# Optimization experiments

Hardware: AMD Instinct MI355X
Metric: run time of the kernel (lower is better)

## Reference

```python
import math
import jax, jax.numpy as jnp
from jax import lax
import numpy as np

D_MODEL = 1024
BATCH = 8
SEQ = 8192
DEPTH = 4
DEC_BATCH = 4
DEC_SEQ = 4096

D_GROUP = 512
N_MIXERS = 3
D_MIX = N_MIXERS * D_GROUP
D_FF = 2816
EPS = 1e-6
CONV_W = 4
CONV_LEFT = CONV_W // 2
CONV_RIGHT = CONV_W - 1 - CONV_LEFT
LRU_BLOCKS = 8
LRU_BLOCK = D_GROUP // LRU_BLOCKS
LRU_C = 8.0
SSD_HEADS = 8
SSD_HEAD_DIM = D_GROUP // SSD_HEADS
SSD_STATE = 64
SSD_GROUPS = 2
SSD_HPG = SSD_HEADS // SSD_GROUPS
SSD_CHUNK = 128
SSD_XBC = D_GROUP + 2 * SSD_GROUPS * SSD_STATE
RET_HEADS = 4
RET_HEAD_DIM = D_GROUP // RET_HEADS
RET_CHUNK = 128
ROPE_BASE = 10000.0
PROJ_SIZES = (D_GROUP, D_GROUP, D_GROUP, SSD_XBC, 2 * SSD_HEADS, D_GROUP, D_GROUP, D_GROUP, D_GROUP)
D_PROJ = 7 * D_GROUP + SSD_XBC + 2 * SSD_HEADS


def _rmsnorm(x, w):
    xf = x.astype(jnp.float32)
    xf = xf * lax.rsqrt(jnp.mean(xf * xf, axis=-1, keepdims=True) + EPS)
    return (xf * w.astype(jnp.float32)).astype(x.dtype)


def _swiglu(x, w_gu, w_down):
    g, u = jnp.split(x @ w_gu, 2, axis=-1)
    return (jax.nn.silu(g) * u) @ w_down


def _centred_dwconv(x, w, b):
    s = x.shape[1]
    xp = jnp.pad(x, ((0, 0), (CONV_LEFT, CONV_RIGHT), (0, 0)))
    out = b
    for tap in range(CONV_W):
        out = out + xp[:, tap:tap + s] * w[tap]
    return out


def _linear_scan(a, b, reverse):
    def combine(e1, e2):
        a1, b1 = e1
        a2, b2 = e2
        return a1 * a2, a2 * b1 + b2
    return lax.associative_scan(combine, (a, b), reverse=reverse, axis=1)[1]


def _rglru_group(xb, gate, conv_w, conv_b, w_a, b_a, w_i, b_i, lam):
    f32 = jnp.float32
    bsz, s, _ = xb.shape
    xc = _centred_dwconv(xb, conv_w, conv_b).astype(f32)
    xblk = xc.reshape(bsz, s, LRU_BLOCKS, LRU_BLOCK)
    h_sum = jnp.zeros_like(xc)
    for d, rev in ((0, False), (1, True)):
        r = jax.nn.sigmoid(jnp.einsum('bsni,nij->bsnj', xblk, w_a[d].astype(f32)).reshape(bsz, s, D_GROUP) + b_a[d].astype(f32))
        i = jax.nn.sigmoid(jnp.einsum('bsni,nij->bsnj', xblk, w_i[d].astype(f32)).reshape(bsz, s, D_GROUP) + b_i[d].astype(f32))
        log_a = -LRU_C * r * jax.nn.softplus(-lam[d].astype(f32))
        u = jnp.sqrt(-jnp.expm1(2.0 * log_a)) * (i * xc)
        h_sum = h_sum + _linear_scan(jnp.exp(log_a), u, rev)
    return h_sum * jax.nn.gelu(gate.astype(f32))


def _ssd_chunked(x, dt, a, bm, cm):
    bsz, s, h, p = x.shape
    L = SSD_CHUNK
    nc = s // L
    x = x.reshape(bsz, nc, L, SSD_GROUPS, SSD_HPG, p)
    dt = dt.reshape(bsz, nc, L, SSD_GROUPS, SSD_HPG)
    bm = bm.reshape(bsz, nc, L, SSD_GROUPS, SSD_STATE)
    cm = cm.reshape(bsz, nc, L, SSD_GROUPS, SSD_STATE)
    acum = jnp.cumsum(dt * a.reshape(SSD_GROUPS, SSD_HPG), axis=2)
    acum_t = jnp.moveaxis(acum, 2, -1)
    dt_t = jnp.moveaxis(dt, 2, -1)
    tril = jnp.tril(jnp.ones((L, L), dtype=bool))
    seg = acum_t[..., :, None] - acum_t[..., None, :]
    decay = jnp.exp(jnp.where(tril, seg, -jnp.inf))
    cb = jnp.einsum('bcign,bcjgn->bcgij', cm, bm)
    w = cb[:, :, :, None] * decay * dt_t[..., None, :]
    y_diag = jnp.einsum('bcgkij,bcjgkp->bcigkp', w, x)
    decay_states = jnp.exp(acum_t[..., -1:] - acum_t) * dt_t
    states = jnp.einsum('bcgkl,bclgn,bclgkp->bcgkpn', decay_states, bm, x)
    chunk_decay = jnp.exp(acum_t[..., -1])

    def step(carry, inp):
        st, ad = inp
        return carry * ad[..., None, None] + st, carry

    init = jnp.zeros((bsz, SSD_GROUPS, SSD_HPG, p, SSD_STATE), x.dtype)
    _, prev = lax.scan(step, init, (jnp.moveaxis(states, 1, 0), jnp.moveaxis(chunk_decay, 1, 0)))
    prev = jnp.moveaxis(prev, 0, 1)
    y_off = jnp.einsum('bclgn,bcgkpn,bcgkl->bclgkp', cm, prev, jnp.exp(acum_t))
    return (y_diag + y_off).reshape(bsz, s, h, p)


def _ssd_group(z, xbc, dt_raw, conv_w, conv_b, dt_bias, a_log, d_skip, norm_w):
    f32 = jnp.float32
    bsz, s, _ = xbc.shape
    nbc = SSD_GROUPS * SSD_STATE
    xbc = jax.nn.silu(_centred_dwconv(xbc, conv_w, conv_b).astype(f32))
    xs = xbc[..., :D_GROUP].reshape(bsz, s, SSD_HEADS, SSD_HEAD_DIM)
    bm = xbc[..., D_GROUP:D_GROUP + nbc].reshape(bsz, s, SSD_GROUPS, SSD_STATE)
    cm = xbc[..., D_GROUP + nbc:].reshape(bsz, s, SSD_GROUPS, SSD_STATE)
    dt = jax.nn.softplus(dt_raw.astype(f32).reshape(bsz, s, 2, SSD_HEADS) + dt_bias.astype(f32))
    a = -jnp.exp(a_log.astype(f32))
    flip = lambda t: jnp.flip(t, axis=1)
    y_f = _ssd_chunked(xs, dt[:, :, 0], a[0], bm, cm)
    y_b = flip(_ssd_chunked(flip(xs), flip(dt[:, :, 1]), a[1], flip(bm), flip(cm)))
    y = (y_f + y_b + d_skip.astype(f32)[:, None] * xs).reshape(bsz, s, D_GROUP)
    y = y * jax.nn.silu(z.astype(f32))
    y = y * lax.rsqrt(jnp.mean(y * y, axis=-1, keepdims=True) + EPS)
    return y * norm_w.astype(f32)


def _rope(t):
    s, d = t.shape[1], t.shape[-1]
    inv_freq = 1.0 / (ROPE_BASE ** (jnp.arange(0, d, 2, dtype=jnp.float32) / d))
    ang = jnp.arange(s, dtype=jnp.float32)[:, None] * inv_freq[None, :]
    cos = jnp.cos(ang)[None, :, None, :]
    sin = jnp.sin(ang)[None, :, None, :]
    t1, t2 = jnp.split(t, 2, axis=-1)
    return jnp.concatenate([t1 * cos - t2 * sin, t1 * sin + t2 * cos], axis=-1)


def _retention_group(q, k, v, g, norm_w):
    f32 = jnp.float32
    bsz, s, _ = q.shape
    L = RET_CHUNK
    nc = s // L
    shp = (bsz, s, RET_HEADS, RET_HEAD_DIM)
    cshp = (bsz, nc, L, RET_HEADS, RET_HEAD_DIM)
    q = _rope(q.astype(f32).reshape(shp)).reshape(cshp)
    k = (_rope(k.astype(f32).reshape(shp)) * RET_HEAD_DIM ** -0.5).reshape(cshp)
    v = v.astype(f32).reshape(cshp)
    log_gamma = jnp.log1p(-jnp.exp2(-5.0 - jnp.arange(RET_HEADS, dtype=f32)))
    pos = jnp.arange(L, dtype=f32)
    d_intra = jnp.exp(log_gamma[:, None, None] * jnp.abs(pos[:, None] - pos[None, :]))
    scores = jnp.einsum('bcihd,bcjhd->bchij', q, k) * d_intra
    y = jnp.einsum('bchij,bcjhe->bcihe', scores, v)
    kv_f = jnp.einsum('bclhd,bclhe,hl->bchde', k, v, jnp.exp(log_gamma[:, None] * (L - 1.0 - pos)[None]))
    kv_b = jnp.einsum('bclhd,bclhe,hl->bchde', k, v, jnp.exp(log_gamma[:, None] * pos[None]))
    cdec = jnp.exp(log_gamma * L)[:, None, None]

    def step(carry, kv):
        return carry * cdec + kv, carry

    init = jnp.zeros((bsz, RET_HEADS, RET_HEAD_DIM, RET_HEAD_DIM), f32)
    _, r_f = lax.scan(step, init, jnp.moveaxis(kv_f, 1, 0))
    _, r_b = lax.scan(step, init, jnp.moveaxis(kv_b, 1, 0), reverse=True)
    r_f = jnp.moveaxis(r_f, 0, 1)
    r_b = jnp.moveaxis(r_b, 0, 1)
    y = y + jnp.einsum('bclhd,bchde,hl->bclhe', q, r_f, jnp.exp(log_gamma[:, None] * (pos + 1.0)[None]))
    y = y + jnp.einsum('bclhd,bchde,hl->bclhe', q, r_b, jnp.exp(log_gamma[:, None] * (L - pos)[None]))
    y = y.reshape(shp)
    mu = jnp.mean(y, axis=-1, keepdims=True)
    var = jnp.mean(jnp.square(y - mu), axis=-1, keepdims=True)
    y = ((y - mu) * lax.rsqrt(var + EPS)).reshape(bsz, s, D_GROUP) * norm_w.astype(f32)
    return y * jax.nn.silu(g.astype(f32))


def _mixer(xn, l, p):
    offsets = [int(o) for o in np.cumsum(PROJ_SIZES)[:-1]]
    (lru_x, lru_gate, ssd_z, ssd_xbc, ssd_dt, ret_q, ret_k, ret_v, ret_g) = jnp.split(xn @ p['w_in'][l], offsets, axis=-1)
    y_lru = _rglru_group(lru_x, lru_gate, p['lru_conv_w'][l], p['lru_conv_b'][l], p['lru_w_a'][l], p['lru_b_a'][l], p['lru_w_i'][l], p['lru_b_i'][l], p['lru_lam'][l])
    y_ssd = _ssd_group(ssd_z, ssd_xbc, ssd_dt, p['ssd_conv_w'][l], p['ssd_conv_b'][l], p['ssd_dt_bias'][l], p['ssd_a_log'][l], p['ssd_d'][l], p['ssd_norm'][l])
    y_ret = _retention_group(ret_q, ret_k, ret_v, ret_g, p['ret_norm'][l])
    y = jnp.concatenate([y_lru, y_ssd, y_ret], axis=-1).astype(xn.dtype)
    return y @ p['w_out'][l]


def _trunk(x, p):
    for l in range(DEPTH):
        x = x + 0.5 * _swiglu(_rmsnorm(x, p['ffn1_norm'][l]), p['ffn1_w_gu'][l], p['ffn1_w_down'][l])
        x = x + _mixer(_rmsnorm(x, p['mix_norm'][l]), l, p)
        x = x + 0.5 * _swiglu(_rmsnorm(x, p['ffn2_norm'][l]), p['ffn2_w_gu'][l], p['ffn2_w_down'][l])
    return _rmsnorm(x, p['final_norm'])


def setup_inputs(seed: int = 0) -> dict:
    key = jax.random.key(seed)
    ks = jax.random.split(key, 26)
    f32 = jnp.float32

    def nrm(k, shape, scale):
        return jax.random.normal(k, shape, f32) * scale

    def gain(k, shape):
        return 1.0 + 0.02 * jax.random.normal(k, shape, f32)

    u = jax.random.uniform(ks[13], (DEPTH, 2, D_GROUP), f32, 0.9, 0.999)
    a0 = u ** (1.0 / LRU_C)
    dt0 = jnp.exp(jax.random.uniform(ks[16], (DEPTH, 2, SSD_HEADS), f32, math.log(1e-3), math.log(1e-1)))
    return {
        'x_prompt': jax.random.normal(ks[0], (BATCH, SEQ, D_MODEL), f32),
        'x_sample': jax.random.normal(ks[1], (DEC_BATCH, DEC_SEQ, D_MODEL), f32),
        'ffn1_norm': gain(ks[2], (DEPTH, D_MODEL)),
        'ffn1_w_gu': nrm(ks[3], (DEPTH, D_MODEL, 2 * D_FF), D_MODEL ** -0.5),
        'ffn1_w_down': nrm(ks[4], (DEPTH, D_FF, D_MODEL), D_FF ** -0.5),
        'mix_norm': gain(ks[5], (DEPTH, D_MODEL)),
        'w_in': nrm(ks[6], (DEPTH, D_MODEL, D_PROJ), D_MODEL ** -0.5),
        'lru_conv_w': nrm(ks[7], (DEPTH, CONV_W, D_GROUP), CONV_W ** -0.5),
        'lru_conv_b': nrm(ks[8], (DEPTH, D_GROUP), 0.02),
        'lru_w_a': nrm(ks[9], (DEPTH, 2, LRU_BLOCKS, LRU_BLOCK, LRU_BLOCK), LRU_BLOCK ** -0.5),
        'lru_b_a': nrm(ks[10], (DEPTH, 2, D_GROUP), 0.02),
        'lru_w_i': nrm(ks[11], (DEPTH, 2, LRU_BLOCKS, LRU_BLOCK, LRU_BLOCK), LRU_BLOCK ** -0.5),
        'lru_b_i': nrm(ks[12], (DEPTH, 2, D_GROUP), 0.02),
        'lru_lam': jnp.log(a0) - jnp.log1p(-a0),
        'ssd_conv_w': nrm(ks[14], (DEPTH, CONV_W, SSD_XBC), CONV_W ** -0.5),
        'ssd_conv_b': nrm(ks[15], (DEPTH, SSD_XBC), 0.02),
        'ssd_dt_bias': dt0 + jnp.log(-jnp.expm1(-dt0)),
        'ssd_a_log': jnp.log(jax.random.uniform(ks[17], (DEPTH, 2, SSD_HEADS), f32, 1.0, 16.0)),
        'ssd_d': gain(ks[18], (DEPTH, SSD_HEADS)),
# ... rest of the reference not shown
```

## Files before the change

kernel.hip:

```cpp
#include <hip/hip_runtime.h>
#include <hip/hip_cooperative_groups.h>
#include <cstdio>
#include <cstdint>
namespace cg = cooperative_groups;
namespace pg8 {
#define PG8_LAS __attribute__((address_space(3)))
typedef unsigned short bf16_t;
typedef short bf16x8 __attribute__((ext_vector_type(8)));
typedef float f32x4 __attribute__((ext_vector_type(4)));
typedef unsigned u32x4 __attribute__((ext_vector_type(4)));
constexpr int BM = 256, BK = 64, HALF = 128, HTB = HALF * BK * 2  , STAGE_BYTES = 8 * HTB, NXCD = 8, WGM = 8;

__host__ __device__ __forceinline__ int lds_byte(int r, int c) { const int st = (r >> 4) * 2 + (c >> 5), rr = r & 15, cc = c & 31, ob = rr * 64 + cc * 2; return st * 1024 + (ob ^ (((ob >> 9) & 1) << 5)); }
__host__ __device__ __forceinline__ void stage_rc(int b, int& R, int& C) { const int st = b / 1024, sb = b % 1024, swz = sb ^ (((sb >> 9) & 1) << 5); R = (st >> 1) * 16 + swz / 64; C = (st & 1) * 32 + (swz % 64) / 2; }
__host__ __device__ __forceinline__ int perm32(int rho) { const int n = rho >> 4, i = rho & 15; return 8 * (i >> 2) + 4 * n + (i & 3); }

struct Unit { int pm, pn; };
struct Gemm { const bf16_t* A; const bf16_t* Bt; int M, N, K; };

struct StaticOrder {
    int nM, nN, nwg, G, c;
    __host__ __device__ void init(int M, int N, int G_, int c_) { nM = M / BM; nN = N / BM; nwg = nM * nN; G = G_; c = c_; }
    __host__ __device__ bool next(int i, Unit& u) const {
        const long L = (long)i * G + c; if (L >= nwg) return false;
// ... 133 lines not shown
#ifndef PG8_ALIGN
#define PG8_ALIGN true
#endif

#define LAS __attribute__((address_space(3)))
typedef unsigned short bf16;
typedef float f32x4 __attribute__((ext_vector_type(4)));
typedef float f32x8 __attribute__((ext_vector_type(8)));
typedef short bf16x8 __attribute__((ext_vector_type(8)));
typedef unsigned u32x4 __attribute__((ext_vector_type(4)));
typedef unsigned u32x2 __attribute__((ext_vector_type(2)));

constexpr int DM = 1024, DFF = 2816, NGU = 5632, NIN = 4608, NMIX = 1536, NLAYER = 4;
constexpr int TT = 81920, THALF = 40960, PLD = NIN  , YLD = NMIX;
constexpr int W_IN_SRC = 4368;
constexpr float EPSN = 1e-6f;
constexpr int PC_LRUX = 0, PC_GATE = 512, PC_Z = 1024, PC_XBC = 1536, PC_Q = 2304, PC_K = 2816, PC_V = 3328, PC_G = 3840, PC_DT = 4352;

constexpr size_t al256(size_t x) { return (x + 255) & ~(size_t)255; }
constexpr size_t SZ_WGU = (size_t)NGU * DM * 2, SZ_WD = (size_t)DM * DFF * 2, SZ_WIN = (size_t)NIN * DM * 2, SZ_WOUT = (size_t)DM * NMIX * 2;
constexpr size_t WS_WGU1 = 0;
constexpr size_t WS_WD1 = WS_WGU1 + NLAYER * SZ_WGU;
constexpr size_t WS_WIN = WS_WD1 + NLAYER * SZ_WD;
constexpr size_t WS_WOUT = WS_WIN + NLAYER * SZ_WIN;
constexpr size_t WS_WGU2 = WS_WOUT + NLAYER * SZ_WOUT;
constexpr size_t WS_WD2 = WS_WGU2 + NLAYER * SZ_WGU;
constexpr size_t WS_XB = al256(WS_WD2 + NLAYER * SZ_WD);
constexpr size_t WS_SSQ = al256(WS_XB + (size_t)TT * DM * 2);
constexpr size_t WS_ROPE = al256(WS_SSQ + (size_t)TT * 16 * 4);
constexpr size_t WS_BIG = al256(WS_ROPE + (size_t)8192 * 64 * 4 * 2);
constexpr size_t WS_PROJ = WS_BIG;
constexpr size_t WS_Y = al256(WS_PROJ + (size_t)THALF * PLD * 2);
constexpr size_t WS_YB = al256(WS_Y + (size_t)THALF * YLD * 2);
constexpr size_t WS_END1 = al256(WS_YB + (size_t)THALF * YLD * 2);
constexpr size_t WS_H = WS_BIG;
constexpr size_t WS_END2 = al256(WS_H + (size_t)TT * DFF * 2);
constexpr size_t WS_NEED = WS_END1 > WS_END2 ? WS_END1 : WS_END2;

constexpr int LDS_BYTES = 147456;

__device__ __forceinline__ float bflo(unsigned w) { return __builtin_bit_cast(float, w << 16); }
__device__ __forceinline__ float bfhi(unsigned w) { return __builtin_bit_cast(float, w & 0xffff0000u); }
__device__ __forceinline__ float bf2f(bf16 b) { return __builtin_bit_cast(float, (unsigned)b << 16); }
__device__ __forceinline__ bf16 f2bf(float f) { unsigned u = __builtin_bit_cast(unsigned, f); return (bf16)((u + 0x7fffu + ((u >> 16) & 1u)) >> 16); }
__device__ __forceinline__ unsigned pk2(float lo, float hi) { return pg8::cvt_pk_bf16(lo, hi); }
__device__ __forceinline__ f32x8 unpack8(u32x4 w) { f32x8 o; o[0] = bflo(w.x); o[1] = bfhi(w.x); o[2] = bflo(w.y); o[3] = bfhi(w.y); o[4] = bflo(w.z); o[5] = bfhi(w.z); o[6] = bflo(w.w); o[7] = bfhi(w.w); return o; }
__device__ __forceinline__ u32x4 pack8(f32x8 v) { u32x4 w; w.x = pk2(v[0], v[1]); w.y = pk2(v[2], v[3]); w.z = pk2(v[4], v[5]); w.w = pk2(v[6], v[7]); return w; }
__device__ __forceinline__ f32x8 ld8f(const float* p) { const f32x4 a = *(const f32x4*)p, b = *(const f32x4*)(p + 4); f32x8 o; o[0] = a[0]; o[1] = a[1]; o[2] = a[2]; o[3] = a[3]; o[4] = b[0]; o[5] = b[1]; o[6] = b[2]; o[7] = b[3]; return o; }
__device__ __forceinline__ float sigm(float x) { return __builtin_amdgcn_rcpf(1.0f + __expf(-x)); }
__device__ __forceinline__ float siluf(float x) { return x * sigm(x); }
__device__ __forceinline__ float softplusf(float x) { return fmaxf(x, 0.f) + log1pf(__expf(-fabsf(x))); }
__device__ __forceinline__ float gelu_tanh(float x) { const float y = 0.7978845608028654f * (x + 0.044715f * x * x * x); const float t = 1.0f - 2.0f * __builtin_amdgcn_rcpf(1.0f + __expf(2.0f * y)); return 0.5f * x * (1.0f + t); }
__device__ __forceinline__ float wave_sum(float v) {
#pragma unroll
    for (int o = 1; o < 64; o <<= 1) v += __shfl_xor(v, o);
    return v;
}
__device__ __forceinline__ float row_rs(const float* ssq, size_t row) {
    const f32x4 a = *(const f32x4*)(ssq + row * 16), b = *(const f32x4*)(ssq + row * 16 + 4), c = *(const f32x4*)(ssq + row * 16 + 8), d = *(const f32x4*)(ssq + row * 16 + 12);
    const float s = ((a[0] + a[1]) + (a[2] + a[3])) + ((b[0] + b[1]) + (b[2] + b[3])) + ((c[0] + c[1]) + (c[2] + c[3])) + ((d[0] + d[1]) + (d[2] + d[3]));
    return rsqrtf(s * (1.0f / DM) + EPSN);
}
__device__ __forceinline__ int launder_tid() { int t = threadIdx.x; asm volatile("" : "+v"(t)); return t; }
#define MFMA16(a, b, c) __builtin_amdgcn_mfma_f32_16x16x32_bf16((a), (b), (c), 0, 0, 0)
__device__ __forceinline__ bf16x8 ldfrag(const LAS bf16* p) { return *(const LAS bf16x8*)p; }

struct EpiGU {
// ... 122 lines not shown
        if (s >= 0 && s < seqlen) {
            const u32x4 raw = *(const u32x4*)(proj + (size_t)(lrow + k - 2) * PLD + pcol);
            acc += ld8f(cw + k * cw_ld + ccol) * unpack8(raw);
        }
    }
    return acc;
}

__device__ __forceinline__ void ret_item(LAS unsigned char* lds, const bf16* proj, bf16* yout, int gv, int vloc, int hd, int dir) {
    const int tid = launder_tid(), wid = __builtin_amdgcn_readfirstlane(tid >> 6), lane = tid & 63, fr = lane & 15, fq = lane >> 4;
    constexpr int LD = 136;
    LAS bf16* KN = (LAS bf16*)lds; LAS bf16* KTW = KN + 128 * LD; LAS bf16* VT = KTW + 128 * LD; LAS bf16* RT = VT + 128 * LD;
    const int seqlen = gv < 8 ? 8192 : 4096;
    const float l2g = log2f(1.0f - exp2f(-5.0f - (float)hd));
    const float cdec = exp2f(l2g * 128.0f);
    const int i0 = 4 * (tid >> 4), c8 = 8 * (tid & 15), qi = 16 * wid + fr;
    float wl[4];
#pragma unroll
    for (int r = 0; r < 4; ++r) wl[r] = exp2f(l2g * (float)(dir ? i0 + r : 127 - (i0 + r)));
    const float rsc = exp2f(l2g * (float)(dir ? 128 - qi : qi + 1));
    f32x4 R[8];
#pragma unroll
    for (int i = 0; i < 8; ++i) R[i] = (f32x4){0.f, 0.f, 0.f, 0.f};
    for (int i = tid; i < 128 * LD / 2; i += 512) ((LAS unsigned*)RT)[i] = 0u;
    u32x4 kraw[4], vraw[4], qraw[4];
#define RET_LOAD(CC) do { const int lr0_ = vloc * 8192 + (CC) * 128; \
        _Pragma("unroll") for (int r = 0; r < 4; ++r) { const bf16* rp_ = proj + (size_t)(lr0_ + i0 + r) * PLD + 128 * hd + c8; kraw[r] = *(const u32x4*)(rp_ + PC_K); vraw[r] = *(const u32x4*)(rp_ + PC_V); } \
        _Pragma("unroll") for (int ks = 0; ks < 4; ++ks) qraw[ks] = *(const u32x4*)(proj + (size_t)(lr0_ + qi) * PLD + PC_Q + 128 * hd + 32 * ks + 8 * fq); } while (0)
    RET_LOAD(dir ? 63 : 0);
    __syncthreads();
    for (int c = 0; c < 64; ++c) {
        const int cc = dir ? 63 - c : c;
        const int lrow0 = vloc * 8192 + cc * 128;
        bool next_reset = false;
        if (c < 63) { const int ncc = dir ? cc - 1 : cc + 1; const int np = (ncc * 128) % seqlen; next_reset = dir ? (np + 128 == seqlen) : (np == 0); }
        {
            if (dir == 0) {
#pragma unroll
                for (int r = 0; r < 4; ++r) *(LAS u32x4*)(KN + (i0 + r) * LD + c8) = kraw[r];
            }
            LAS bf16* kt = KTW + c8 * LD + i0; LAS bf16* vt = VT + c8 * LD + i0;
#pragma unroll
            for (int m = 0; m < 4; ++m) {
                u32x2 we, wo;
                we.x = pk2(bflo(kraw[0][m]) * wl[0], bflo(kraw[1][m]) * wl[1]); we.y = pk2(bflo(kraw[2][m]) * wl[2], bflo(kraw[3][m]) * wl[3]);
                wo.x = pk2(bfhi(kraw[0][m]) * wl[0], bfhi(kraw[1][m]) * wl[1]); wo.y = pk2(bfhi(kraw[2][m]) * wl[2], bfhi(kraw[3][m]) * wl[3]);
                *(LAS u32x2*)(kt + (2 * m) * LD) = we; *(LAS u32x2*)(kt + (2 * m + 1) * LD) = wo;
                u32x2 ve, vo;
                ve.x = (vraw[0][m] & 0xffffu) | (vraw[1][m] << 16); ve.y = (vraw[2][m] & 0xffffu) | (vraw[3][m] << 16);
                vo.x = (vraw[0][m] >> 16) | (vraw[1][m] & 0xffff0000u); vo.y = (vraw[2][m] >> 16) | (vraw[3][m] & 0xffff0000u);
                *(LAS u32x2*)(vt + (2 * m) * LD) = ve; *(LAS u32x2*)(vt + (2 * m + 1) * LD) = vo;
            }
        }
        bf16x8 qf[4];
#pragma unroll
        for (int ks = 0; ks < 4; ++ks) qf[ks] = __builtin_bit_cast(bf16x8, qraw[ks]);
        if (c < 63) { const int ncc = dir ? cc - 1 : cc + 1; RET_LOAD(ncc); }
        __syncthreads();
        unsigned sp[8][2];
        if (dir == 0) {
#pragma unroll
            for (int ct = 0; ct < 8; ++ct) {
                f32x4 a = (f32x4){0.f, 0.f, 0.f, 0.f};
#pragma unroll
                for (int ks = 0; ks < 4; ++ks) a = MFMA16(ldfrag(KN + (16 * ct + fr) * LD + 32 * ks + 8 * fq), qf[ks], a);
                const int j0 = 16 * ct + 4 * fq;
                float dv[4];
#pragma unroll
                for (int e = 0; e < 4; ++e) { const int dd = qi - (j0 + e); dv[e] = a[e] * exp2f(l2g * (float)(dd < 0 ? -dd : dd)); }
                sp[ct][0] = pk2(dv[0], dv[1]); sp[ct][1] = pk2(dv[2], dv[3]);
            }
            __syncthreads();
#pragma unroll
            for (int ct = 0; ct < 8; ++ct) { u32x2 w; w.x = sp[ct][0]; w.y = sp[ct][1]; *(LAS u32x2*)(KN + qi * LD + 16 * ct + 4 * fq) = w; }
        }
        {
            f32x4 Y[8];
#pragma unroll
            for (int ct = 0; ct < 8; ++ct) {
                f32x4 a = (f32x4){0.f, 0.f, 0.f, 0.f};
#pragma unroll
                for (int ks = 0; ks < 4; ++ks) a = MFMA16(ldfrag(RT + (16 * ct + fr) * LD + 32 * ks + 8 * fq), qf[ks], a);
                Y[ct] = a * rsc;
            }
            if (dir == 0) {
#pragma unroll
                for (int ks = 0; ks < 4; ++ks) {
                    const bf16x8 pf = ldfrag(KN + qi * LD + 32 * ks + 8 * fq);
#pragma unroll
                    for (int ct = 0; ct < 8; ++ct) Y[ct] = MFMA16(ldfrag(VT + (16 * ct + fr) * LD + 32 * ks + 8 * fq), pf, Y[ct]);
                }
            }
            bf16* yo = yout + (size_t)(lrow0 + qi) * YLD + 1024 + 128 * hd + 4 * fq;
#pragma unroll
            for (int ct = 0; ct < 8; ++ct) { u32x2 w; w.x = pk2(Y[ct][0], Y[ct][1]); w.y = pk2(Y[ct][2], Y[ct][3]); *(u32x2*)(yo + 16 * ct) = w; }
        }
#pragma unroll
        for (int ct = 0; ct < 8; ++ct) R[ct] *= cdec;
#pragma unroll
        for (int ks = 0; ks < 4; ++ks) {
            const bf16x8 kf = ldfrag(KTW + (16 * wid + fr) * LD + 32 * ks + 8 * fq);
#pragma unroll
            for (int ct = 0; ct < 8; ++ct) R[ct] = MFMA16(kf, ldfrag(VT + (16 * ct + fr) * LD + 32 * ks + 8 * fq), R[ct]);
        }
        if (next_reset) {
#pragma unroll
            for (int ct = 0; ct < 8; ++ct) R[ct] = (f32x4){0.f, 0.f, 0.f, 0.f};
        }
        __syncthreads();
#pragma unroll
        for (int ct = 0; ct < 8; ++ct) { u32x2 w; w.x = pk2(R[ct][0], R[ct][1]); w.y = pk2(R[ct][2], R[ct][3]); *(LAS u32x2*)(RT + (16 * ct + fr) * LD + 16 * wid + 4 * fq) = w; }
    }
#undef RET_LOAD
    __syncthreads();
}

__device__ __forceinline__ void ssd_item(LAS unsigned char* lds, const bf16* proj, bf16* yout, const float* cw, const float* cb, const float* dt_bias, const float* a_log, const float* dskip,
                                         int gv, int vloc, int hh, int dir) {
    const int tid = launder_tid(), wid = __builtin_amdgcn_readfirstlane(tid >> 6), lane = tid & 63, fr = lane & 15, fq = lane >> 4;
    constexpr int LDL = 136, LDS_ = 72;
    LAS bf16* XST = (LAS bf16*)lds;
    LAS bf16* CN = XST + 64 * LDL;
    LAS bf16* BN = CN + 128 * LDS_;
    LAS bf16* BTW = BN + 128 * LDS_;
    LAS bf16* PP = BTW + 64 * LDL;
    LAS bf16* HL = PP + 128 * LDL;
    LAS float* DT = (LAS float*)(HL + 64 * LDS_);
    LAS float* ACUM = DT + 128;
    LAS float* CWL = ACUM + 128;
    const int seqlen = gv < 8 ? 8192 : 4096, grp = hh >> 2;
    const float aneg = -__expf(a_log[dir * 8 + hh]), dtb = dt_bias[dir * 8 + hh], dsk = dskip[hh];
    const int cg8 = tid % 24, rb = tid / 24, sec = cg8 >> 3, c8 = (cg8 & 7) * 8, i0 = 8 * rb;
    const int xc = sec == 0 ? 64 * hh + c8 : (sec == 1 ? 512 + 64 * grp + c8 : 640 + 64 * grp + c8);
    const bool stager = tid < 384;
    f32x4 Hc[2];
    Hc[0] = (f32x4){0.f, 0.f, 0.f, 0.f}; Hc[1] = (f32x4){0.f, 0.f, 0.f, 0.f};
    for (int i = tid; i < 64 * LDS_ / 2; i += 512) ((LAS unsigned*)HL)[i] = 0u;
    for (int i = tid; i < 5 * 192; i += 512) { const int k = i / 192, cc2 = i % 192, s2 = cc2 >> 6, o = cc2 & 63; const int col = s2 == 0 ? 64 * hh + o : (s2 == 1 ? 512 + 64 * grp + o : 640 + 64 * grp + o);
        CWL[i] = k < 4 ? cw[k * 768 + col] : cb[col]; }
    u32x4 raw[11]; float dtraw = 0.f;
#define SSD_LOAD(CC) do { const int lr0_ = vloc * 8192 + (CC) * 128, p0_ = ((CC) * 128) % seqlen; \
        if (stager) { _Pragma("unroll") for (int r = 0; r < 11; ++r) { const int s_ = p0_ + i0 - 2 + r; raw[r] = (u32x4){0u, 0u, 0u, 0u}; \
            if (s_ >= 0 && s_ < seqlen) raw[r] = *(const u32x4*)(proj + (size_t)(lr0_ + i0 - 2 + r) * PLD + PC_XBC + xc); } } \
        if (tid < 128) dtraw = bf2f(proj[(size_t)(lr0_ + tid) * PLD + PC_DT + dir * 8 + hh]); } while (0)
    SSD_LOAD(dir ? 63 : 0);
    __syncthreads();
    for (int c = 0; c < 64; ++c) {
        const int cc = dir ? 63 - c : c;
        const int lrow0 = vloc * 8192 + cc * 128;
        bool next_reset = false;
        if (c < 63) { const int ncc = dir ? cc - 1 : cc + 1; const int np = (ncc * 128) % seqlen; next_reset = dir ? (np + 128 == seqlen) : (np == 0); }
        if (tid < 128) DT[tid] = softplusf(dtraw + dtb);
        __syncthreads();
        float tot;
        {
            const float x0 = DT[2 * lane] * aneg, x1 = DT[2 * lane + 1] * aneg;
            float s = x0 + x1;
#pragma unroll
            for (int o = 1; o < 64; o <<= 1) { const float t = __shfl_up(s, o); if (lane >= o) s += t; }
            tot = __shfl(s, 63);
            const float p1 = s, p0 = s - x1;
            if (dir == 0) { ACUM[2 * lane] = p0; ACUM[2 * lane + 1] = p1; }
            else { ACUM[2 * lane] = tot - p0 + x0; ACUM[2 * lane + 1] = tot - p1 + x1; }
        }
        if (stager) {
#pragma unroll
            for (int hc = 0; hc < 2; ++hc) {
                const int cl = 8 * cg8 + 4 * hc;
                const f32x4 w0 = *(const LAS f32x4*)(CWL + 0 * 192 + cl), w1 = *(const LAS f32x4*)(CWL + 1 * 192 + cl), w2 = *(const LAS f32x4*)(CWL + 2 * 192 + cl),
                            w3 = *(const LAS f32x4*)(CWL + 3 * 192 + cl), bb = *(const LAS f32x4*)(CWL + 4 * 192 + cl);
                f32x4 ring[4] = {bb, bb, bb, bb};
                u32x2 pv[4];
#pragma unroll
                for (int r = 0; r < 11; ++r) {
                    const unsigned xa = raw[r][2 * hc], xb = raw[r][2 * hc + 1];
                    const f32x4 x = (f32x4){bflo(xa), bfhi(xa), bflo(xb), bfhi(xb)};
                    if (r <= 7) ring[r & 3] += w0 * x;
                    if (r >= 1 && r <= 8) ring[(r - 1) & 3] += w1 * x;
                    if (r >= 2 && r <= 9) ring[(r - 2) & 3] += w2 * x;
                    if (r >= 3) {
                        const int od = r - 3;
                        f32x4 t = ring[od & 3] + w3 * x;
                        ring[od & 3] = bb;
#pragma unroll
                        for (int e = 0; e < 4; ++e) t[e] = siluf(t[e]);
                        u32x2 pk; pk.x = pk2(t[0], t[1]); pk.y = pk2(t[2], t[3]);
                        if (sec == 0) pv[od & 3] = pk;
                        else if (sec == 1) { *(LAS u32x2*)(BN + (i0 + od) * LDS_ + c8 + 4 * hc) = pk; const float wr = __expf(tot - ACUM[i0 + od]) * DT[i0 + od];
                            u32x2 pw; pw.x = pk2(t[0] * wr, t[1] * wr); pw.y = pk2(t[2] * wr, t[3] * wr); pv[od & 3] = pw; }
                        else *(LAS u32x2*)(CN + (i0 + od) * LDS_ + c8 + 4 * hc) = pk;
                        if ((od & 3) == 3 && sec != 2) {
                            LAS bf16* dstT = (sec == 0 ? XST : BTW) + (c8 + 4 * hc) * LDL + i0 + (od - 3);
#pragma unroll
                            for (int m = 0; m < 2; ++m) {
                                u32x2 we, wo;
                                we.x = (pv[0][m] & 0xffffu) | (pv[1][m] << 16); we.y = (pv[2][m] & 0xffffu) | (pv[3][m] << 16);
                                wo.x = (pv[0][m] >> 16) | (pv[1][m] & 0xffff0000u); wo.y = (pv[2][m] >> 16) | (pv[3][m] & 0xffff0000u);
                                *(LAS u32x2*)(dstT + (2 * m) * LDL) = we; *(LAS u32x2*)(dstT + (2 * m + 1) * LDL) = wo;
                            }
                        }
                    }
                }
            }
        }
        if (c < 63) { const int ncc = dir ? cc - 1 : cc + 1; SSD_LOAD(ncc); }
        __syncthreads();
        const int qi = 16 * wid + fr;
        bf16x8 cf[2];
        cf[0] = ldfrag(CN + qi * LDS_ + 8 * fq); cf[1] = ldfrag(CN + qi * LDS_ + 32 + 8 * fq);
        const float aci = ACUM[qi];
#pragma unroll
        for (int ct = 0; ct < 8; ++ct) {
            f32x4 a = (f32x4){0.f, 0.f, 0.f, 0.f};
#pragma unroll
            for (int ks = 0; ks < 2; ++ks) a = MFMA16(ldfrag(BN + (16 * ct + fr) * LDS_ + 32 * ks + 8 * fq), cf[ks], a);
            const int j0 = 16 * ct + 4 * fq;
            const f32x4 acj = *(const LAS f32x4*)(ACUM + j0), dtj = *(const LAS f32x4*)(DT + j0);
            float wv[4];
#pragma unroll
            for (int e = 0; e < 4; ++e) { const int j = j0 + e; const bool ok = dir ? (j >= qi) : (j <= qi); wv[e] = ok ? a[e] * __expf(aci - acj[e]) * dtj[e] : 0.f; }
            u32x2 w; w.x = pk2(wv[0], wv[1]); w.y = pk2(wv[2], wv[3]);
            *(LAS u32x2*)(PP + qi * LDL + j0) = w;
        }
        {
            const float ea = __expf(aci);
            f32x4 Y[4];
#pragma unroll
            for (int pt = 0; pt < 4; ++pt) {
                f32x4 a = (f32x4){0.f, 0.f, 0.f, 0.f};
#pragma unroll
                for (int ks = 0; ks < 2; ++ks) a = MFMA16(ldfrag(HL + (16 * pt + fr) * LDS_ + 32 * ks + 8 * fq), cf[ks], a);
                Y[pt] = a * ea;
// ... 95 lines not shown
                f32x4 av, uv;
#pragma unroll
                for (int e = 0; e < 4; ++e) {
                    const float r = sigm(Gt[ct][e] + ba[e]), ig = sigm(Gt[ct + 4][e] + bi[e]);
                    const float la = -r * sp[e];
                    const float a = __expf(la);
                    av[e] = a;
                    uv[e] = sqrtf(fmaxf((1.0f - a) * (1.0f + a), 0.f)) * ig * xv[e];
                }
                *(LAS f32x4*)(AA + t * 64 + c0) = av; *(LAS f32x4*)(UU + t * 64 + c0) = uv;
            }
        }
        __syncthreads();
        {
            const int ch = tid & 63, seg = tid >> 6;
            float Pp = 1.f, h = 0.f;
#pragma unroll
            for (int k = 0; k < 16; ++k) { const int o = seg * 16 + k, tt = dir ? 127 - o : o; const float a = AA[tt * 64 + ch], u = UU[tt * 64 + ch]; h = a * h + u; Pp *= a; }
            AGG[(seg * 64 + ch) * 2] = Pp; AGG[(seg * 64 + ch) * 2 + 1] = h;
            __syncthreads();
            float cin = CARRY[(c & 1) * 64 + ch];
            for (int s = 0; s < seg; ++s) cin = AGG[(s * 64 + ch) * 2] * cin + AGG[(s * 64 + ch) * 2 + 1];
            h = cin;
            bf16* yo = yout + (size_t)lrow0 * YLD + 64 * nb + ch;
#pragma unroll
            for (int k = 0; k < 16; ++k) { const int o = seg * 16 + k, tt = dir ? 127 - o : o; const float a = AA[tt * 64 + ch], u = UU[tt * 64 + ch]; h = a * h + u; yo[(size_t)tt * YLD] = f2bf(h); }
            if (seg == 7) CARRY[((c + 1) & 1) * 64 + ch] = next_reset ? 0.f : h;
        }
    }
#undef LRU_LOAD
    __syncthreads();
}

__global__ void __launch_bounds__(512, 2) mega_fwd(Args args) {
    extern __shared__ __attribute__((aligned(16))) unsigned char lds_raw[];
    LAS unsigned char* lds = (LAS unsigned char*)lds_raw;
    cg::grid_group grid = cg::this_grid();
    const int tid = threadIdx.x, lane = tid & 63, wid = __builtin_amdgcn_readfirstlane(tid >> 6), G = gridDim.x, bx = blockIdx.x;
    unsigned char* ws; float* X;
    { KArgsPtr KA0 = kargs(); ws = KA0->ws; X = KA0->out; }
    bf16* XB = (bf16*)(ws + WS_XB); float* SSQ = (float*)(ws + WS_SSQ);
    float* RCOS = (float*)(ws + WS_ROPE); float* RSIN = RCOS + 8192 * 64;
    bf16* PROJ = (bf16*)(ws + WS_PROJ); bf16* YF = (bf16*)(ws + WS_Y); bf16* YBK = (bf16*)(ws + WS_YB); bf16* HB = (bf16*)(ws + WS_H);
    const int gw = bx * 8 + wid, NGW = G * 8;

    {
        KArgsPtr KA = kargs();
        LAS float* scr = (LAS float*)(lds + wid * 16384);
        constexpr int I_GU = (DM / 64) * (NGU / 32), I_D = (DFF / 64) * (DM / 32), I_IN = (DM / 64) * (NIN / 32), I_OUT = (NMIX / 64) * (DM / 32);
        constexpr int I_LAYER = 2 * I_GU + 2 * I_D + I_IN + I_OUT;
        for (int it = gw; it < NLAYER * I_LAYER; it += NGW) {
            const int l = it / I_LAYER; int r = it % I_LAYER;
            if (r < I_GU) { transpose_item(KA->in[3] + (size_t)l * DM * NGU, DM, NGU, NGU, KA->in[2] + l * DM, (bf16*)(ws + WS_WGU1 + l * SZ_WGU), 1, r, lane, scr); continue; } r -= I_GU;
            if (r < I_GU) { transpose_item(KA->in[23] + (size_t)l * DM * NGU, DM, NGU, NGU, KA->in[22] + l * DM, (bf16*)(ws + WS_WGU2 + l * SZ_WGU), 1, r, lane, scr); continue; } r -= I_GU;
            if (r < I_D) { transpose_item(KA->in[4] + (size_t)l * DFF * DM, DFF, DM, DM, nullptr, (bf16*)(ws + WS_WD1 + l * SZ_WD), 0, r, lane, scr); continue; } r -= I_D;
            if (r < I_D) { transpose_item(KA->in[24] + (size_t)l * DFF * DM, DFF, DM, DM, nullptr, (bf16*)(ws + WS_WD2 + l * SZ_WD), 0, r, lane, scr); continue; } r -= I_D;
            if (r < I_IN) { transpose_item(KA->in[6] + (size_t)l * DM * W_IN_SRC, DM, W_IN_SRC, NIN, KA->in[5] + l * DM, (bf16*)(ws + WS_WIN + l * SZ_WIN), 2, r, lane, scr); continue; } r -= I_IN;
            transpose_item(KA->in[21] + (size_t)l * NMIX * DM, NMIX, DM, DM, nullptr, (bf16*)(ws + WS_WOUT + l * SZ_WOUT), 0, r, lane, scr);
        }
        for (int m = gw; m < TT; m += NGW) {
            const float* src = m < 65536 ? KA->in[0] + (size_t)m * DM : KA->in[1] + (size_t)(m - 65536) * DM;
            float s = 0.f;
#pragma unroll
            for (int j = 0; j < 4; ++j) {
                const f32x4 v = *(const f32x4*)(src + 256 * j + 4 * lane);
                *(f32x4*)(X + (size_t)m * DM + 256 * j + 4 * lane) = v;
                u32x2 w; w.x = pk2(v[0], v[1]); w.y = pk2(v[2], v[3]);
                *(u32x2*)(XB + (size_t)m * DM + 256 * j + 4 * lane) = w;
                s += (v[0] * v[0] + v[1] * v[1]) + (v[2] * v[2] + v[3] * v[3]);
            }
            s = wave_sum(s);
            if (lane < 16) SSQ[(size_t)m * 16 + lane] = lane == 0 ? s : 0.f;
        }
        for (int i = bx * 512 + tid; i < 8192 * 64; i += G * 512) {
            const int pos = i >> 6, f = i & 63;
            const float inv = 1.0f / powf(10000.0f, (float)(2 * f) / 128.0f);
            const float ang = (float)pos * inv;
            RCOS[i] = cosf(ang); RSIN[i] = sinf(ang);
        }
    }
    grid.sync();

    for (int l = 0; l < NLAYER; ++l) {
        for (int st = 0; st < 3; ++st) {
            const int nsub = st == 1 ? 2 : 1;
            for (int sub = 0; sub < nsub; ++sub) {
                if (st != 1) {
                    const bf16* Wgu = (const bf16*)(ws + (st == 0 ? WS_WGU1 : WS_WGU2) + l * SZ_WGU);
                    pg8::Gemm g{XB, Wgu, TT, NGU, DM}; pg8::StaticOrder S; S.init(TT, NGU, G, bx);
                    EpiGU E{HB, SSQ};
#ifndef NO_GU
                    pg8::gemm_phase<EpiGU, pg8::StaticOrder, PG8_ALIGN, PG8_SP2>(lds, g, S, E);
#endif
                } else {
                    const bf16* Win = (const bf16*)(ws + WS_WIN + l * SZ_WIN);
                    pg8::Gemm g{XB + (size_t)sub * THALF * DM, Win, THALF, NIN, DM}; pg8::StaticOrder S; S.init(THALF, NIN, G, bx);
                    EpiProj E{PROJ, SSQ, sub * THALF, RCOS, RSIN};
#ifndef NO_PROJ
                    pg8::gemm_phase<EpiProj, pg8::StaticOrder, PG8_ALIGN, PG8_SP2>(lds, g, S, E);
#endif
                }
                grid.sync();
                if (st == 1) {
                    for (int item = bx; item < 200; item += G) {
                        KArgsPtr KA = kargs();
                        if (item < 40) {
                            const int vloc = item >> 3, hd = (item & 7) >> 1, dir = item & 1;
#ifndef NO_RET
                            ret_item(lds, PROJ, dir ? YBK : YF, sub * 5 + vloc, vloc, hd, dir);
#endif
                        } else if (item < 120) {
                            const int q = item - 40, vloc = q >> 4, hh = (q & 15) >> 1, dir = q & 1;
#ifndef NO_SSD
                            ssd_item(lds, PROJ, dir ? YBK : YF, KA->in[14] + (size_t)l * 4 * 768, KA->in[15] + l * 768, KA->in[16] + l * 16, KA->in[17] + l * 16, KA->in[18] + l * 8,
                                     sub * 5 + vloc, vloc, hh, dir);
#endif
                        } else {
                            const int q = item - 120, vloc = q >> 4, nb = (q & 15) >> 1, dir = q & 1;
#ifndef NO_LRU
                            lru_item(lds, PROJ, dir ? YBK : YF, KA->in[7] + (size_t)l * 4 * 512, KA->in[8] + l * 512, KA->in[9] + (size_t)l * 2 * 8 * 64 * 64, KA->in[10] + l * 1024,
                                     KA->in[11] + (size_t)l * 2 * 8 * 64 * 64, KA->in[12] + l * 1024, KA->in[13] + l * 1024, sub * 5 + vloc, vloc, nb, dir);
#endif
                        }
                    }
                    grid.sync();
                    {
                        KArgsPtr KA = kargs();
                        const float* ssd_norm = KA->in[19] + l * 512; const float* ret_norm = KA->in[20] + l * 512;
                        const f32x8 nw_s = ld8f(ssd_norm + 8 * lane), nw_r = ld8f(ret_norm + 8 * lane);
                        for (int row = gw; row < THALF; row += NGW) {
                            bf16* yr = YF + (size_t)row * YLD; const bf16* yb = YBK + (size_t)row * YLD; const bf16* pr = PROJ + (size_t)row * PLD;
                            {
                                const f32x8 a = unpack8(*(const u32x4*)(yr + 8 * lane)), b = unpack8(*(const u32x4*)(yb + 8 * lane)), gt = unpack8(*(const u32x4*)(pr + PC_GATE + 8 * lane));
                                f32x8 o;
#pragma unroll
                                for (int e = 0; e < 8; ++e) o[e] = (a[e] + b[e]) * gelu_tanh(gt[e]);
                                *(u32x4*)(yr + 8 * lane) = pack8(o);
                            }
                            {
                                const f32x8 a = unpack8(*(const u32x4*)(yr + 512 + 8 * lane)), b = unpack8(*(const u32x4*)(yb + 512 + 8 * lane)), z = unpack8(*(const u32x4*)(pr + PC_Z + 8 * lane));
                                f32x8 v; float ss = 0.f;
#pragma unroll
                                for (int e = 0; e < 8; ++e) { v[e] = (a[e] + b[e]) * siluf(z[e]); ss += v[e] * v[e]; }
                                ss = wave_sum(ss);
                                const float rs = rsqrtf(ss * (1.0f / 512.0f) + EPSN);
                                *(u32x4*)(yr + 512 + 8 * lane) = pack8(v * rs * nw_s);
                            }
                            {
                                const f32x8 a = unpack8(*(const u32x4*)(yr + 1024 + 8 * lane)), b = unpack8(*(const u32x4*)(yb + 1024 + 8 * lane)), gg = unpack8(*(const u32x4*)(pr + PC_G + 8 * lane));
                                f32x8 v = a + b; float s1 = 0.f;
#pragma unroll
                                for (int e = 0; e < 8; ++e) s1 += v[e];
                                s1 += __shfl_xor(s1, 1); s1 += __shfl_xor(s1, 2); s1 += __shfl_xor(s1, 4); s1 += __shfl_xor(s1, 8);
                                const float mu = s1 * (1.0f / 128.0f); float s2 = 0.f;
#pragma unroll
                                for (int e = 0; e < 8; ++e) { v[e] -= mu; s2 += v[e] * v[e]; }
                                s2 += __shfl_xor(s2, 1); s2 += __shfl_xor(s2, 2); s2 += __shfl_xor(s2, 4); s2 += __shfl_xor(s2, 8);
                                const float rs = rsqrtf(s2 * (1.0f / 128.0f) + EPSN);
                                f32x8 o;
#pragma unroll
                                for (int e = 0; e < 8; ++e) o[e] = v[e] * rs * nw_r[e] * siluf(gg[e]);
                                *(u32x4*)(yr + 1024 + 8 * lane) = pack8(o);
                            }
                        }
                    }
                    grid.sync();
                }
                {
                    pg8::Gemm g; float coef; int roff;
                    if (st != 1) { g = pg8::Gemm{HB, (const bf16*)(ws + (st == 0 ? WS_WD1 : WS_WD2) + l * SZ_WD), TT, DM, DFF}; coef = 0.5f; roff = 0; }
                    else { g = pg8::Gemm{YF, (const bf16*)(ws + WS_WOUT + l * SZ_WOUT), THALF, DM, NMIX}; coef = 1.0f; roff = sub * THALF; }
                    pg8::StaticOrder S; S.init(g.M, g.N, G, bx);
                    EpiRes E{X, XB, SSQ, coef, roff};
#ifndef NO_RES
                    pg8::gemm_phase<EpiRes, pg8::StaticOrder, PG8_ALIGN, PG8_SP2>(lds, g, S, E);
#endif
                }
                grid.sync();
            }
        }
    }
    {
        KArgsPtr KA = kargs();
        const float* fw = KA->in[25];
        for (int m = gw; m < TT; m += NGW) {
            const float rs = row_rs(SSQ, (size_t)m);
#pragma unroll
            for (int j = 0; j < 4; ++j) {
                float* p = X + (size_t)m * DM + 256 * j + 4 * lane;
                const f32x4 v = *(const f32x4*)p, w = *(const f32x4*)(fw + 256 * j + 4 * lane);
                *(f32x4*)p = v * rs * w;
            }
        }
    }
}

extern "C" void kernel_launch(void* const* d_in, const int* in_sizes, int n_in, void* d_out, int out_size, void* d_ws, size_t ws_size, hipStream_t stream) {
    static int grid = 0;
    if (grid == 0) {
        if (n_in != 26 || out_size != TT * DM || ws_size < WS_NEED) { fprintf(stderr, "kernel_launch: unexpected problem (n_in %d, out %d, ws %zu, need %zu)\n", n_in, out_size, ws_size, (size_t)WS_NEED); grid = -1; return; }
        int dev = 0, cus = 0, per_cu = 0;
        if (hipGetDevice(&dev) != hipSuccess || hipDeviceGetAttribute(&cus, hipDeviceAttributeMultiprocessorCount, dev) != hipSuccess) { grid = -1; return; }
        if (hipFuncSetAttribute((const void*)mega_fwd, hipFuncAttributeMaxDynamicSharedMemorySize, LDS_BYTES) != hipSuccess) { fprintf(stderr, "kernel_launch: hipFuncSetAttribute failed\n"); grid = -1; return; }
        if (hipOccupancyMaxActiveBlocksPerMultiprocessor(&per_cu, (const void*)mega_fwd, 512, LDS_BYTES) != hipSuccess || per_cu < 1) { fprintf(stderr, "kernel_launch: occupancy query says %d\n", per_cu); per_cu = 1; }
        (void)hipGetLastError();
        grid = cus;
    }
    if (grid < 0) return;
    Args a{};
    for (int i = 0; i < 26; ++i) a.in[i] = (const float*)d_in[i];
    a.out = (float*)d_out; a.ws = (unsigned char*)d_ws;
    void* kargs[] = {&a};
    hipError_t e = hipLaunchCooperativeKernel((const void*)mega_fwd, dim3(grid), dim3(512), kargs, LDS_BYTES, stream);
    if (e != hipSuccess) fprintf(stderr, "kernel_launch: cooperative launch failed: %s (grid %d)\n", hipGetErrorString(e), grid);
}
```

Measured before the change: 22.60 ms.

## Precompute SSD depthwise conv once per layer and balance retention intra-chunk work across directions

The SSD depthwise conv plus SiLU over the xBC columns now runs in a separate grid-wide prepass. It writes a bf16 buffer in workspace, so the 16 per-head and per-direction SSD items no longer each redo the conv with halo loads. The SSD items just read the precomputed rows. Retention's intra-chunk diagonal work, previously done only by the forward direction, is now split between directions by chunk parity to even out the load. The cost is an extra grid sync, extra workspace traffic for the conv buffer, and more workspace memory.

```diff
diff --git a/kernel.hip b/kernel.hip
--- a/kernel.hip
+++ b/kernel.hip
@@ -189,7 +189,8 @@
 constexpr size_t WS_PROJ = WS_BIG;
 constexpr size_t WS_Y = al256(WS_PROJ + (size_t)THALF * PLD * 2);
 constexpr size_t WS_YB = al256(WS_Y + (size_t)THALF * YLD * 2);
-constexpr size_t WS_END1 = al256(WS_YB + (size_t)THALF * YLD * 2);
+constexpr size_t WS_CXB = al256(WS_YB + (size_t)THALF * YLD * 2);
+constexpr size_t WS_END1 = al256(WS_CXB + (size_t)THALF * 768 * 2);
 constexpr size_t WS_H = WS_BIG;
 constexpr size_t WS_END2 = al256(WS_H + (size_t)TT * DFF * 2);
 constexpr size_t WS_NEED = WS_END1 > WS_END2 ? WS_END1 : WS_END2;
@@ -378,10 +379,11 @@
     for (int c = 0; c < 64; ++c) {
         const int cc = dir ? 63 - c : c;
         const int lrow0 = vloc * 8192 + cc * 128;
+        const bool do_intra = ((cc & 1) == dir);
         bool next_reset = false;
         if (c < 63) { const int ncc = dir ? cc - 1 : cc + 1; const int np = (ncc * 128) % seqlen; next_reset = dir ? (np + 128 == seqlen) : (np == 0); }
         {
-            if (dir == 0) {
+            if (do_intra) {
 #pragma unroll
                 for (int r = 0; r < 4; ++r) *(LAS u32x4*)(KN + (i0 + r) * LD + c8) = kraw[r];
             }
@@ -404,7 +406,7 @@
         if (c < 63) { const int ncc = dir ? cc - 1 : cc + 1; RET_LOAD(ncc); }
         __syncthreads();
         unsigned sp[8][2];
-        if (dir == 0) {
+        if (do_intra) {
 #pragma unroll
             for (int ct = 0; ct < 8; ++ct) {
                 f32x4 a = (f32x4){0.f, 0.f, 0.f, 0.f};
@@ -429,7 +431,7 @@
                 for (int ks = 0; ks < 4; ++ks) a = MFMA16(ldfrag(RT + (16 * ct + fr) * LD + 32 * ks + 8 * fq), qf[ks], a);
                 Y[ct] = a * rsc;
             }
-            if (dir == 0) {
+            if (do_intra) {
 #pragma unroll
                 for (int ks = 0; ks < 4; ++ks) {
                     const bf16x8 pf = ldfrag(KN + qi * LD + 32 * ks + 8 * fq);
@@ -461,7 +463,7 @@
     __syncthreads();
 }
 
-__device__ __forceinline__ void ssd_item(LAS unsigned char* lds, const bf16* proj, bf16* yout, const float* cw, const float* cb, const float* dt_bias, const float* a_log, const float* dskip,
+__device__ __forceinline__ void ssd_item(LAS unsigned char* lds, const bf16* proj, const bf16* cxb, bf16* yout, const float* dt_bias, const float* a_log, const float* dskip,
                                          int gv, int vloc, int hh, int dir) {
     const int tid = launder_tid(), wid = __builtin_amdgcn_readfirstlane(tid >> 6), lane = tid & 63, fr = lane & 15, fq = lane >> 4;
     constexpr int LDL = 136, LDS_ = 72;
@@ -482,12 +484,9 @@
     f32x4 Hc[2];
     Hc[0] = (f32x4){0.f, 0.f, 0.f, 0.f}; Hc[1] = (f32x4){0.f, 0.f, 0.f, 0.f};
     for (int i = tid; i < 64 * LDS_ / 2; i += 512) ((LAS unsigned*)HL)[i] = 0u;
-    for (int i = tid; i < 5 * 192; i += 512) { const int k = i / 192, cc2 = i % 192, s2 = cc2 >> 6, o = cc2 & 63; const int col = s2 == 0 ? 64 * hh + o : (s2 == 1 ? 512 + 64 * grp + o : 640 + 64 * grp + o);
-        CWL[i] = k < 4 ? cw[k * 768 + col] : cb[col]; }
-    u32x4 raw[11]; float dtraw = 0.f;
-#define SSD_LOAD(CC) do { const int lr0_ = vloc * 8192 + (CC) * 128, p0_ = ((CC) * 128) % seqlen; \
-        if (stager) { _Pragma("unroll") for (int r = 0; r < 11; ++r) { const int s_ = p0_ + i0 - 2 + r; raw[r] = (u32x4){0u, 0u, 0u, 0u}; \
-            if (s_ >= 0 && s_ < seqlen) raw[r] = *(const u32x4*)(proj + (size_t)(lr0_ + i0 - 2 + r) * PLD + PC_XBC + xc); } } \
+    u32x4 raw[8]; float dtraw = 0.f;
+#define SSD_LOAD(CC) do { const int lr0_ = vloc * 8192 + (CC) * 128; \
+        if (stager) { _Pragma("unroll") for (int r = 0; r < 8; ++r) raw[r] = *(const u32x4*)(cxb + (size_t)(lr0_ + i0 + r) * 768 + xc); } \
         if (tid < 128) dtraw = bf2f(proj[(size_t)(lr0_ + tid) * PLD + PC_DT + dir * 8 + hh]); } while (0)
     SSD_LOAD(dir ? 63 : 0);
     __syncthreads();
@@ -512,38 +511,22 @@
         if (stager) {
 #pragma unroll
             for (int hc = 0; hc < 2; ++hc) {
-                const int cl = 8 * cg8 + 4 * hc;
-                const f32x4 w0 = *(const LAS f32x4*)(CWL + 0 * 192 + cl), w1 = *(const LAS f32x4*)(CWL + 1 * 192 + cl), w2 = *(const LAS f32x4*)(CWL + 2 * 192 + cl),
-                            w3 = *(const LAS f32x4*)(CWL + 3 * 192 + cl), bb = *(const LAS f32x4*)(CWL + 4 * 192 + cl);
-                f32x4 ring[4] = {bb, bb, bb, bb};
                 u32x2 pv[4];
 #pragma unroll
-                for (int r = 0; r < 11; ++r) {
-                    const unsigned xa = raw[r][2 * hc], xb = raw[r][2 * hc + 1];
-                    const f32x4 x = (f32x4){bflo(xa), bfhi(xa), bflo(xb), bfhi(xb)};
-                    if (r <= 7) ring[r & 3] += w0 * x;
-                    if (r >= 1 && r <= 8) ring[(r - 1) & 3] += w1 * x;
-                    if (r >= 2 && r <= 9) ring[(r - 2) & 3] += w2 * x;
-                    if (r >= 3) {
-                        const int od = r - 3;
-                        f32x4 t = ring[od & 3] + w3 * x;
-                        ring[od & 3] = bb;
-#pragma unroll
-                        for (int e = 0; e < 4; ++e) t[e] = siluf(t[e]);
-                        u32x2 pk; pk.x = pk2(t[0], t[1]); pk.y = pk2(t[2], t[3]);
-                        if (sec == 0) pv[od & 3] = pk;
-                        else if (sec == 1) { *(LAS u32x2*)(BN + (i0 + od) * LDS_ + c8 + 4 * hc) = pk; const float wr = __expf(tot - ACUM[i0 + od]) * DT[i0 + od];
-                            u32x2 pw; pw.x = pk2(t[0] * wr, t[1] * wr); pw.y = pk2(t[2] * wr, t[3] * wr); pv[od & 3] = pw; }
-                        else *(LAS u32x2*)(CN + (i0 + od) * LDS_ + c8 + 4 * hc) = pk;
-                        if ((od & 3) == 3 && sec != 2) {
-                            LAS bf16* dstT = (sec == 0 ? XST : BTW) + (c8 + 4 * hc) * LDL + i0 + (od - 3);
-#pragma unroll
-                            for (int m = 0; m < 2; ++m) {
-                                u32x2 we, wo;
-                                we.x = (pv[0][m] & 0xffffu) | (pv[1][m] << 16); we.y = (pv[2][m] & 0xffffu) | (pv[3][m] << 16);
-                                wo.x = (pv[0][m] >> 16) | (pv[1][m] & 0xffff0000u); wo.y = (pv[2][m] >> 16) | (pv[3][m] & 0xffff0000u);
-                                *(LAS u32x2*)(dstT + (2 * m) * LDL) = we; *(LAS u32x2*)(dstT + (2 * m + 1) * LDL) = wo;
-                            }
+                for (int od = 0; od < 8; ++od) {
+                    u32x2 pk; pk.x = raw[od][2 * hc]; pk.y = raw[od][2 * hc + 1];
+                    if (sec == 0) pv[od & 3] = pk;
+                    else if (sec == 1) { *(LAS u32x2*)(BN + (i0 + od) * LDS_ + c8 + 4 * hc) = pk; const float wr = __expf(tot - ACUM[i0 + od]) * DT[i0 + od];
+                        u32x2 pw; pw.x = pk2(bflo(pk.x) * wr, bfhi(pk.x) * wr); pw.y = pk2(bflo(pk.y) * wr, bfhi(pk.y) * wr); pv[od & 3] = pw; }
+                    else *(LAS u32x2*)(CN + (i0 + od) * LDS_ + c8 + 4 * hc) = pk;
+                    if ((od & 3) == 3 && sec != 2) {
+                        LAS bf16* dstT = (sec == 0 ? XST : BTW) + (c8 + 4 * hc) * LDL + i0 + (od - 3);
+#pragma unroll
+                        for (int m = 0; m < 2; ++m) {
+                            u32x2 we, wo;
+                            we.x = (pv[0][m] & 0xffffu) | (pv[1][m] << 16); we.y = (pv[2][m] & 0xffffu) | (pv[3][m] << 16);
+                            wo.x = (pv[0][m] >> 16) | (pv[1][m] & 0xffff0000u); wo.y = (pv[2][m] >> 16) | (pv[3][m] & 0xffff0000u);
+                            *(LAS u32x2*)(dstT + (2 * m) * LDL) = we; *(LAS u32x2*)(dstT + (2 * m + 1) * LDL) = wo;
                         }
                     }
                 }
@@ -705,11 +688,49 @@
     __syncthreads();
 }
 
+__device__ __forceinline__ void conv_prepass(const bf16* proj, bf16* cxb, const float* cw, const float* cb, int sub, int bx, int G) {
+    const int tid = launder_tid();
+    for (int id = bx * 512 + tid; id < 96 * (THALF / 32); id += G * 512) {
+        const int cgp = id % 96, seg = id / 96, xc = 8 * cgp;
+        const int row0 = seg * 32, gv = sub * 5 + (row0 >> 13), seqlen = gv < 8 ? 8192 : 4096, posb = row0 % seqlen;
+#pragma unroll 1
+        for (int blk = 0; blk < 4; ++blk) {
+            const int r0 = row0 + 8 * blk, p0 = posb + 8 * blk;
+            u32x4 raw[11];
+#pragma unroll
+            for (int r = 0; r < 11; ++r) { const int s_ = p0 - 2 + r; raw[r] = (u32x4){0u, 0u, 0u, 0u}; if (s_ >= 0 && s_ < seqlen) raw[r] = *(const u32x4*)(proj + (size_t)(r0 - 2 + r) * PLD + PC_XBC + xc); }
+#pragma unroll
+            for (int hc = 0; hc < 2; ++hc) {
+                const int cl = xc + 4 * hc;
+                const f32x4 w0 = *(const f32x4*)(cw + 0 * 768 + cl), w1 = *(const f32x4*)(cw + 1 * 768 + cl), w2 = *(const f32x4*)(cw + 2 * 768 + cl), w3 = *(const f32x4*)(cw + 3 * 768 + cl), bb = *(const f32x4*)(cb + cl);
+                f32x4 ring[4] = {bb, bb, bb, bb};
+#pragma unroll
+                for (int r = 0; r < 11; ++r) {
+                    const unsigned xa = raw[r][2 * hc], xb = raw[r][2 * hc + 1];
+                    const f32x4 x = (f32x4){bflo(xa), bfhi(xa), bflo(xb), bfhi(xb)};
+                    if (r <= 7) ring[r & 3] += w0 * x;
+                    if (r >= 1 && r <= 8) ring[(r - 1) & 3] += w1 * x;
+                    if (r >= 2 && r <= 9) ring[(r - 2) & 3] += w2 * x;
+                    if (r >= 3) {
+                        const int od = r - 3;
+                        f32x4 t = ring[od & 3] + w3 * x;
+                        ring[od & 3] = bb;
+#pragma unroll
+                        for (int e = 0; e < 4; ++e) t[e] = siluf(t[e]);
+                        u32x2 pk; pk.x = pk2(t[0], t[1]); pk.y = pk2(t[2], t[3]);
+                        *(u32x2*)(cxb + (size_t)(r0 + od) * 768 + cl) = pk;
+                    }
+                }
+            }
+        }
+    }
+}
+
 __global__ void __launch_bounds__(512, 2) mega_fwd(Args args) {
     extern __shared__ __attribute__((aligned(16))) unsigned char lds_raw[];
     LAS unsigned char* lds = (LAS unsigned char*)lds_raw;
     cg::grid_group grid = cg::this_grid();
-    const int tid = threadIdx.x, lane = tid & 63, wid = __builtin_amdgcn_readfirstlane(tid >> 6), G = gridDim.x, bx = blockIdx.x;
+    const int wid = __builtin_amdgcn_readfirstlane(launder_tid() >> 6), G = gridDim.x, bx = blockIdx.x;
     unsigned char* ws; float* X;
     { KArgsPtr KA0 = kargs(); ws = KA0->ws; X = KA0->out; }
     bf16* XB = (bf16*)(ws + WS_XB); float* SSQ = (float*)(ws + WS_SSQ);
@@ -719,6 +740,7 @@
 
     {
         KArgsPtr KA = kargs();
+        const int tid = launder_tid(), lane = tid & 63;
         LAS float* scr = (LAS float*)(lds + wid * 16384);
         constexpr int I_GU = (DM / 64) * (NGU / 32), I_D = (DFF / 64) * (DM / 32), I_IN = (DM / 64) * (NIN / 32), I_OUT = (NMIX / 64) * (DM / 32);
         constexpr int I_LAYER = 2 * I_GU + 2 * I_D + I_IN + I_OUT;
@@ -775,6 +797,9 @@
                 }
                 grid.sync();
                 if (st == 1) {
+                    bf16* CXB = (bf16*)(ws + WS_CXB);
+                    { KArgsPtr KA = kargs(); conv_prepass(PROJ, CXB, KA->in[14] + (size_t)l * 4 * 768, KA->in[15] + l * 768, sub, bx, G); }
+                    grid.sync();
                     for (int item = bx; item < 200; item += G) {
                         KArgsPtr KA = kargs();
                         if (item < 40) {
@@ -785,7 +810,7 @@
                         } else if (item < 120) {
                             const int q = item - 40, vloc = q >> 4, hh = (q & 15) >> 1, dir = q & 1;
 #ifndef NO_SSD
-                            ssd_item(lds, PROJ, dir ? YBK : YF, KA->in[14] + (size_t)l * 4 * 768, KA->in[15] + l * 768, KA->in[16] + l * 16, KA->in[17] + l * 16, KA->in[18] + l * 8,
+                            ssd_item(lds, PROJ, CXB, dir ? YBK : YF, KA->in[16] + l * 16, KA->in[17] + l * 16, KA->in[18] + l * 8,
                                      sub * 5 + vloc, vloc, hh, dir);
 #endif
                         } else {
@@ -799,6 +824,7 @@
                     grid.sync();
                     {
                         KArgsPtr KA = kargs();
+                        const int tid = launder_tid(), lane = tid & 63;
                         const float* ssd_norm = KA->in[19] + l * 512; const float* ret_norm = KA->in[20] + l * 512;
                         const f32x8 nw_s = ld8f(ssd_norm + 8 * lane), nw_r = ld8f(ret_norm + 8 * lane);
                         for (int row = gw; row < THALF; row += NGW) {
@@ -855,6 +881,7 @@
     }
     {
         KArgsPtr KA = kargs();
+        const int tid = launder_tid(), lane = tid & 63;
         const float* fw = KA->in[25];
         for (int m = gw; m < TT; m += NGW) {
             const float rs = row_rs(SSQ, (size_t)m);
```

Result: no change. 22.50 ms (-0.4%).
